# Kernel optimization log

Hardware: AMD Instinct MI355X
Metric: run time of the kernel (lower is better)

The kernel has to match this reference:

```python
import jax, jax.numpy as jnp
from jax import lax
import numpy as np

D_MODEL = 1024
BATCH = 8
SEQ = 4096
DEPTH = 4

HEAD_DIM = 64
PLE_DIM = 256
D_FF = 4 * D_MODEL
EPS = 1e-6

GDN_WIDTH = D_MODEL // 4
GDN_HEADS = GDN_WIDTH // HEAD_DIM
CONV_WIDTH = 4
GDN_CHUNK = 64

MLSTM_WIDTH = D_MODEL // 4
MLSTM_HEADS = MLSTM_WIDTH // HEAD_DIM
MLSTM_CHUNK = 64
GATE_SOFTCAP = 15.0

SWA_WIDTH = D_MODEL - GDN_WIDTH - MLSTM_WIDTH
SWA_Q_HEADS = SWA_WIDTH // HEAD_DIM
SWA_KV_HEADS = SWA_Q_HEADS // 4
SWA_GROUP = SWA_Q_HEADS // SWA_KV_HEADS
SWA_WINDOW = 128
SWA_BLOCK = 128
ROPE_THETA = 500000.0
ROPE_DIM = HEAD_DIM // 4

MIX_WIDTH = GDN_WIDTH + MLSTM_WIDTH + SWA_WIDTH
IN_SPLITS = (
    GDN_WIDTH, GDN_WIDTH, GDN_WIDTH, GDN_WIDTH, GDN_HEADS, GDN_HEADS,
    MLSTM_WIDTH, MLSTM_WIDTH, MLSTM_WIDTH, MLSTM_WIDTH, MLSTM_HEADS, MLSTM_HEADS,
    SWA_WIDTH, SWA_KV_HEADS * HEAD_DIM, SWA_KV_HEADS * HEAD_DIM,
)
IN_COLS = sum(IN_SPLITS)


def rms_norm(x, g):
    xf = x.astype(jnp.float32)
    y = xf * lax.rsqrt(jnp.mean(xf * xf, axis=-1, keepdims=True) + EPS)
    return (y * g.astype(jnp.float32)).astype(x.dtype)


def split_cols(t, sizes):
    offs = np.cumsum(np.array(sizes))[:-1].tolist()
    return jnp.split(t, offs, axis=-1)


def l2_normalize(x):
    return x * lax.rsqrt(jnp.sum(x * x, axis=-1, keepdims=True) + EPS)


def softcap(x, cap):
    return cap * jnp.tanh(x / cap)


def causal_depthwise_conv(x, w):
    K = w.shape[0]
    seq = x.shape[1]
    xp = jnp.pad(x, ((0, 0), (K - 1, 0), (0, 0)))
    out = xp[:, 0:seq] * w[0]
    for j in range(1, K):
        out = out + xp[:, j:j + seq] * w[j]
    return out


def to_chunked_heads(t, n_heads, chunk):
    bsz, seq, _ = t.shape
    return t.reshape(bsz, seq // chunk, chunk, n_heads, -1).transpose(0, 3, 1, 2, 4)


def to_chunked_gates(t, chunk):
    bsz, seq, n_heads = t.shape
    return t.reshape(bsz, seq // chunk, chunk, n_heads).transpose(0, 3, 1, 2)


def from_scan_heads(o):
    n, bsz, h, c, d = o.shape
    return o.transpose(1, 0, 3, 2, 4).reshape(bsz, n * c, h, d)


def rope_tables(positions):
    inv_freq = ROPE_THETA ** (-jnp.arange(0, ROPE_DIM, 2, dtype=jnp.float32) / ROPE_DIM)
    ang = positions.astype(jnp.float32)[..., None] * inv_freq
    return jnp.cos(ang), jnp.sin(ang)


def apply_partial_rope(x, cos, sin):
    half = ROPE_DIM // 2
    cos = cos.astype(x.dtype)
    sin = sin.astype(x.dtype)
    x1 = x[..., :half]
    x2 = x[..., half:ROPE_DIM]
    return jnp.concatenate([x1 * cos - x2 * sin, x2 * cos + x1 * sin, x[..., ROPE_DIM:]], axis=-1)


def gated_delta_net(q, k, v, z, beta_pre, a_pre, conv_w, a_log, dt_bias, norm_w):
    bsz, seq, _ = q.shape
    H, D, C = GDN_HEADS, HEAD_DIM, GDN_CHUNK
    f32 = jnp.float32
    qkv = jax.nn.silu(causal_depthwise_conv(jnp.concatenate([q, k, v], axis=-1), conv_w).astype(f32))
    q, k, v = (to_chunked_heads(t, H, C) for t in jnp.split(qkv, 3, axis=-1))
    q = l2_normalize(q) * (D ** -0.5)
    k = l2_normalize(k)
    beta = to_chunked_gates(jax.nn.sigmoid(beta_pre.astype(f32)), C)
    g = -jnp.exp(a_log.astype(f32)) * jax.nn.softplus(a_pre.astype(f32) + dt_bias.astype(f32))
    gc = jnp.cumsum(to_chunked_gates(g, C), axis=-1)
    causal = jnp.tril(jnp.ones((C, C), dtype=bool))
    strict = jnp.tril(jnp.ones((C, C), dtype=bool), -1)
    decay = jnp.exp(jnp.where(causal, gc[..., :, None] - gc[..., None, :], -jnp.inf))
    k_beta = k * beta[..., None]
    kk = jnp.einsum('bhncd,bhnsd->bhncs', k_beta, k) * decay
    lhs = jnp.eye(C, dtype=f32) + jnp.where(strict, kk, 0.0)
    rhs = jnp.concatenate([v * beta[..., None], k_beta * jnp.exp(gc)[..., None]], axis=-1)
    u, w = jnp.split(lax.linalg.triangular_solve(lhs, rhs, left_side=True, lower=True), 2, axis=-1)
    qk = jnp.einsum('bhncd,bhnsd->bhncs', q, k) * decay
    q_dec = q * jnp.exp(gc)[..., None]
    g_last = gc[..., -1]
    k_dec = k * jnp.exp(g_last[..., None] - gc)[..., None]

    def step(state, xs):
        u_c, w_c, qk_c, qd_c, kd_c, gl_c = xs
        v_new = u_c - jnp.einsum('bhcd,bhde->bhce', w_c, state)
        o = jnp.einsum('bhcd,bhde->bhce', qd_c, state) + jnp.einsum('bhcs,bhse->bhce', qk_c, v_new)
        state = state * jnp.exp(gl_c)[..., None, None] + jnp.einsum('bhcd,bhce->bhde', kd_c, v_new)
        return state, o

    xs = tuple(jnp.moveaxis(t, 2, 0) for t in (u, w, qk, q_dec, k_dec, g_last))
    _, o = lax.scan(step, jnp.zeros((bsz, H, D, D), f32), xs)
    o = from_scan_heads(o)
    o = rms_norm(o, norm_w) * jax.nn.silu(z.astype(f32).reshape(bsz, seq, H, D))
    return o.reshape(bsz, seq, H * D)


def mlstm(q, k, v, o_pre, i_pre, f_pre, i_bias, f_bias, norm_w):
    bsz, seq, _ = q.shape
    H, D, L = MLSTM_HEADS, HEAD_DIM, MLSTM_CHUNK
    f32 = jnp.float32
    q = to_chunked_heads(q.astype(f32), H, L)
    k = to_chunked_heads(k.astype(f32), H, L) * (D ** -0.5)
    v = to_chunked_heads(v.astype(f32), H, L)
    ig = to_chunked_gates(softcap(i_pre.astype(f32) + i_bias.astype(f32), GATE_SOFTCAP), L)
    lf = to_chunked_gates(jax.nn.log_sigmoid(softcap(f_pre.astype(f32) + f_bias.astype(f32), GATE_SOFTCAP)), L)
    b = jnp.cumsum(lf, axis=-1)
    causal = jnp.tril(jnp.ones((L, L), dtype=bool))
    dmat = jnp.where(causal, b[..., :, None] - b[..., None, :] + ig[..., None, :], -jnp.inf)
    m_intra = jnp.max(dmat, axis=-1)
    qk = jnp.einsum('bhnld,bhnsd->bhnls', q, k) * jnp.exp(dmat - m_intra[..., None])
    num_intra = jnp.einsum('bhnls,bhnse->bhnle', qk, v)
    den_intra = jnp.sum(qk, axis=-1)
    w_end = b[..., -1:] - b + ig
    m_chunk = jnp.max(w_end, axis=-1)
    e_end = jnp.exp(w_end - m_chunk[..., None])
    c_chunk = jnp.einsum('bhnl,bhnld,bhnle->bhnde', e_end, k, v)
    n_chunk = jnp.einsum('bhnl,bhnld->bhnd', e_end, k)
    b_last = b[..., -1]

    def step(carry, xs):
        c, n, m = carry
        q_c, b_c, mi_c, num_c, den_c, bl_c, mc_c, cc_c, nc_c = xs
        a = b_c + m[..., None]
        m_t = jnp.maximum(a, mi_c)
        s_inter = jnp.exp(a - m_t)
        s_intra = jnp.exp(mi_c - m_t)
        num = s_inter[..., None] * jnp.einsum('bhld,bhde->bhle', q_c, c) + s_intra[..., None] * num_c
        den = s_inter * jnp.einsum('bhld,bhd->bhl', q_c, n) + s_intra * den_c
        h = num / jnp.maximum(jnp.abs(den), jnp.exp(-m_t))[..., None]
        m_new = jnp.maximum(bl_c + m, mc_c)
        s_old = jnp.exp(bl_c + m - m_new)
        s_new = jnp.exp(mc_c - m_new)
        c = s_old[..., None, None] * c + s_new[..., None, None] * cc_c
        n = s_old[..., None] * n + s_new[..., None] * nc_c
        return (c, n, m_new), h

    xs = tuple(jnp.moveaxis(t, 2, 0) for t in (q, b, m_intra, num_intra, den_intra, b_last, m_chunk, c_chunk, n_chunk))
    init = (jnp.zeros((bsz, H, D, D), f32), jnp.zeros((bsz, H, D), f32), jnp.zeros((bsz, H), f32))
    _, h = lax.scan(step, init, xs)
    h = rms_norm(from_scan_heads(h), norm_w.reshape(H, D))
    h = h * jax.nn.sigmoid(o_pre.astype(f32).reshape(bsz, seq, H, D))
    return h.reshape(bsz, seq, H * D)


def sliding_window_attention(q, k, v, sinks, cos, sin):
    bsz, seq, _ = q.shape
    Hkv, G, D, T = SWA_KV_HEADS, SWA_GROUP, HEAD_DIM, SWA_BLOCK
    NB = seq // T
    q = apply_partial_rope(q.reshape(bsz, seq, Hkv, G, D), cos[:, :, None, None, :], sin[:, :, None, None, :])
    k = apply_partial_rope(k.reshape(bsz, seq, Hkv, D), cos[:, :, None, :], sin[:, :, None, :])
    v = v.reshape(bsz, seq, Hkv, D)
    qb = q.reshape(bsz, NB, T, Hkv, G, D)

    def band(t):
        tb = t.reshape(bsz, NB, T, Hkv, D)
        prev = jnp.pad(tb, ((0, 0), (1, 0), (0, 0), (0, 0), (0, 0)))[:, :-1]
        return jnp.concatenate([prev, tb], axis=2)

    kw, vw = band(k), band(v)
    s = jnp.einsum('bnqhgd,bnkhd->bnhgqk', qb, kw).astype(jnp.float32) * (D ** -0.5)
    qi = jnp.arange(T)[:, None] + T
    ki = jnp.arange(2 * T)[None, :]
    in_window = (ki <= qi) & (ki > qi - SWA_WINDOW)
    has_prev = (jnp.arange(NB) > 0)[:, None, None] | (ki >= T)[None]
    mask = in_window[None] & has_prev
    s = jnp.where(mask[None, :, None, None], s, -jnp.inf)
    sink = jnp.broadcast_to(sinks.astype(jnp.float32).reshape(1, 1, Hkv, G, 1, 1), s.shape[:-1] + (1,))
    probs = jax.nn.softmax(jnp.concatenate([s, sink], axis=-1), axis=-1)[..., :-1]
    out = jnp.einsum('bnhgqk,bnkhd->bnqhgd', probs.astype(v.dtype), vw)
    return out.reshape(bsz, seq, Hkv * G * D)


def setup_inputs(seed: int = 0) -> dict:
    key = jax.random.key(seed)
    ks = jax.random.split(key, 24)
    f32 = jnp.float32

    def nrm(k_, shape, scale):
        return jax.random.normal(k_, shape, f32) * scale

    def gain(k_, shape):
        return 1.0 + 0.02 * jax.random.normal(k_, shape, f32)

    x = jax.random.normal(ks[0], (BATCH, SEQ, D_MODEL), f32)
    p = jax.random.normal(ks[1], (DEPTH, BATCH, SEQ, PLE_DIM), f32)
    offsets = jax.random.randint(ks[2], (BATCH, 1), 0, 1024, dtype=jnp.int32)
    positions = offsets + jnp.arange(SEQ, dtype=jnp.int32)[None, :]
    w_in = nrm(ks[3], (DEPTH, D_MODEL, IN_COLS), D_MODEL ** -0.5)
    conv_w = nrm(ks[4], (DEPTH, CONV_WIDTH, 3 * GDN_WIDTH), CONV_WIDTH ** -0.5)
    gdn_a_log = jnp.log(jax.random.uniform(ks[5], (DEPTH, GDN_HEADS), f32, 1.0, 16.0))
    dt = jnp.exp(jax.random.uniform(ks[6], (DEPTH, GDN_HEADS), f32, np.log(1e-3), np.log(1e-1)))
    gdn_dt_bias = dt + jnp.log(-jnp.expm1(-dt))
    gdn_norm = gain(ks[7], (DEPTH, HEAD_DIM))
    mlstm_i_bias = nrm(ks[8], (DEPTH, MLSTM_HEADS), 0.1)
    mlstm_f_bias = jax.random.uniform(ks[9], (DEPTH, MLSTM_HEADS), f32, 3.0, 6.0)
    mlstm_norm = gain(ks[10], (DEPTH, MLSTM_WIDTH))
    attn_sinks = nrm(ks[11], (DEPTH, SWA_Q_HEADS), 0.5)
    w_out = nrm(ks[12], (DEPTH, MIX_WIDTH, D_MODEL), MIX_WIDTH ** -0.5)
    norm_mix = gain(ks[13], (DEPTH, D_MODEL))
    norm_mlp = gain(ks[14], (DEPTH, D_MODEL))
# ... rest of the reference not shown
```

## Files before the change

kernel.hip:

```cpp
#include <hip/hip_runtime.h>
#include <hip/hip_cooperative_groups.h>
#include <cstdio>
#include <cstdint>
#include <cmath>
namespace pg8 {
#define PG8_LAS __attribute__((address_space(3)))
typedef unsigned short bf16_t;
typedef short bf16x8 __attribute__((ext_vector_type(8)));
typedef float f32x4 __attribute__((ext_vector_type(4)));
typedef unsigned u32x4 __attribute__((ext_vector_type(4)));
constexpr int BM = 256, BK = 64, HALF = 128, HTB = HALF * BK * 2  , STAGE_BYTES = 8 * HTB, NXCD = 8, WGM = 8;

__host__ __device__ __forceinline__ int lds_byte(int r, int c) { const int st = (r >> 4) * 2 + (c >> 5), rr = r & 15, cc = c & 31, ob = rr * 64 + cc * 2; return st * 1024 + (ob ^ (((ob >> 9) & 1) << 5)); }
__host__ __device__ __forceinline__ void stage_rc(int b, int& R, int& C) { const int st = b / 1024, sb = b % 1024, swz = sb ^ (((sb >> 9) & 1) << 5); R = (st >> 1) * 16 + swz / 64; C = (st & 1) * 32 + (swz % 64) / 2; }
__host__ __device__ __forceinline__ int perm32(int rho) { const int n = rho >> 4, i = rho & 15; return 8 * (i >> 2) + 4 * n + (i & 3); }

struct Unit { int pm, pn; };
struct Gemm { const bf16_t* A; const bf16_t* Bt; int M, N, K; };

struct StaticOrder {
    int nM, nN, nwg, G, c;
    __host__ __device__ void init(int M, int N, int G_, int c_) { nM = M / BM; nN = N / BM; nwg = nM * nN; G = G_; c = c_; }
    __host__ __device__ bool next(int i, Unit& u) const {
        const long L = (long)i * G + c; if (L >= nwg) return false;
// ... 8 lines not shown

__device__ __forceinline__ unsigned cvt_pk_bf16(float lo, float hi) { unsigned r; asm volatile("v_cvt_pk_bf16_f32 %0, %1, %2" : "=v"(r) : "v"(lo), "v"(hi)); return r; }
typedef unsigned u32x2 __attribute__((ext_vector_type(2)));
constexpr float RMS_EPS = 1e-6f;
__device__ __forceinline__ float row_rstd(const float* ssq, int row) {
    const f32x4* p = (const f32x4*)(ssq + (size_t)row * 16);
    const f32x4 a = p[0], b = p[1], c = p[2], d = p[3];
    const float s = ((a[0] + a[1]) + (a[2] + a[3])) + ((b[0] + b[1]) + (b[2] + b[3])) + ((c[0] + c[1]) + (c[2] + c[3])) + ((d[0] + d[1]) + (d[2] + d[3]));
    return __builtin_amdgcn_rsqf(s * (1.0f / 1024.0f) + RMS_EPS);
}
struct RstdOrder : StaticOrder {
    const float* ssq; int need; int wave_id; PG8_LAS float* slots; mutable int cnt;
    __device__ __forceinline__ void a_ready(const Unit& u) const {
        if (need) {
            int ln; asm volatile("v_mbcnt_lo_u32_b32 %0, -1, 0\n\tv_mbcnt_hi_u32_b32 %0, -1, %0" : "=v"(ln));
            const int t = wave_id * 64 + ln;
            if (t < 256) slots[(cnt & 1) * 256 + t] = row_rstd(ssq, u.pm * BM + t);
        }
        ++cnt;
    }
};
struct EpiAny {
    static constexpr bool PERM = true, AFTER_DRAIN = false;
    int mode; float* ssq_out; const float* base; float* xout; bf16_t* ob; const bf16_t* pp; float* gates; const PG8_LAS float* rslots; mutable int cnt;
    __device__ __forceinline__ void operator()(const f32x4 (&acc)[2][2][4][2], const Unit& u, int wr, int wc, int fr, int fq) const {
        const int row0 = u.pm * BM + wr * 64 + fr; const int col0 = u.pn * BM + wc * 32 + 8 * fq;
        float rsv[2][4];
        if (mode != 2 && mode != 3) { const PG8_LAS float* rl = rslots + (cnt & 1) * 256 + wr * 64 + fr;
#pragma unroll
            for (int ai = 0; ai < 2; ++ai)
#pragma unroll
                for (int m = 0; m < 4; ++m) rsv[ai][m] = rl[ai * HALF + m * 16]; }
        else {
#pragma unroll
            for (int ai = 0; ai < 2; ++ai)
#pragma unroll
                for (int m = 0; m < 4; ++m) rsv[ai][m] = 1.f; }
        ++cnt;
        if (mode <= 2) {
            const int ld = mode == 0 ? 2816 : mode == 1 ? 4096 : 1024;
            if (mode != 0 || u.pn < 11) {
#pragma unroll
                for (int ai = 0; ai < 2; ++ai)
#pragma unroll
                    for (int m = 0; m < 4; ++m) { const int row = row0 + ai * HALF + m * 16; const float rs = rsv[ai][m]; bf16_t* rowp = ob + (size_t)row * ld + col0;
#pragma unroll
                        for (int bj = 0; bj < 2; ++bj) { f32x4 v0 = acc[ai][bj][m][0] * rs, v1 = acc[ai][bj][m][1] * rs;
                            if (mode == 1) {
#pragma unroll
                                for (int e = 0; e < 4; ++e) { const float a = fmaxf(v0[e], 0.f), b = fmaxf(v1[e], 0.f); v0[e] = a * a; v1[e] = b * b; } }
                            u32x4 w; w.x = cvt_pk_bf16(v0[0], v0[1]); w.y = cvt_pk_bf16(v0[2], v0[3]); w.z = cvt_pk_bf16(v1[0], v1[1]); w.w = cvt_pk_bf16(v1[2], v1[3]);
                            *(u32x4*)(rowp + bj * HALF) = w; }
                        if (m & 1) asm volatile("" ::: "memory"); }
            } else if (wc == 0 && fq < 2) {
#pragma unroll
                for (int ai = 0; ai < 2; ++ai)
#pragma unroll
                    for (int m = 0; m < 4; ++m) { const int row = row0 + ai * HALF + m * 16; const float rs = rsv[ai][m]; float* gp = gates + (size_t)row * 16 + 8 * fq;
                        *(f32x4*)(gp) = acc[ai][0][m][0] * rs; *(f32x4*)(gp + 4) = acc[ai][0][m][1] * rs; }
            }
        } else {
#pragma unroll
            for (int ap = 0; ap < 4; ++ap) { const int ai = ap >> 1, mb = (ap & 1) * 2;
                f32x4 bv[2][2][2]; u32x4 pw[2][2];
#pragma unroll
                for (int mi = 0; mi < 2; ++mi) { const size_t off = (size_t)(row0 + ai * HALF + (mb + mi) * 16) * 1024 + col0;
#pragma unroll
                    for (int bj = 0; bj < 2; ++bj) { bv[mi][bj][0] = *(const f32x4*)(base + off + bj * HALF); bv[mi][bj][1] = *(const f32x4*)(base + off + bj * HALF + 4);
                        if (mode == 4) pw[mi][bj] = *(const u32x4*)(pp + off + bj * HALF); else pw[mi][bj] = (u32x4){0u, 0u, 0u, 0u}; } }
                asm volatile("" ::: "memory");
#pragma unroll
                for (int mi = 0; mi < 2; ++mi) { const int m = mb + mi; const int row = row0 + ai * HALF + m * 16; const size_t off = (size_t)row * 1024 + col0; const float rs = rsv[ai][m];
                    float s = 0.f;
#pragma unroll
                    for (int bj = 0; bj < 2; ++bj) {
                        f32x4 a0 = acc[ai][bj][m][0], a1 = acc[ai][bj][m][1];
                        if (mode == 4) { const u32x4 q = pw[mi][bj];
                            const f32x4 p0 = (f32x4){__uint_as_float(q.x << 16), __uint_as_float(q.x & 0xffff0000u), __uint_as_float(q.y << 16), __uint_as_float(q.y & 0xffff0000u)}, p1 = (f32x4){__uint_as_float(q.z << 16), __uint_as_float(q.z & 0xffff0000u), __uint_as_float(q.w << 16), __uint_as_float(q.w & 0xffff0000u)};
#pragma unroll
                            for (int e = 0; e < 4; ++e) { a0[e] = p0[e] * __builtin_amdgcn_rcpf(1.0f + __expf(-a0[e] * rs)); a1[e] = p1[e] * __builtin_amdgcn_rcpf(1.0f + __expf(-a1[e] * rs)); } }
                        const f32x4 o0 = bv[mi][bj][0] + a0, o1 = bv[mi][bj][1] + a1;
                        *(f32x4*)(xout + off + bj * HALF) = o0; *(f32x4*)(xout + off + bj * HALF + 4) = o1;
                        u32x4 w; w.x = cvt_pk_bf16(o0[0], o0[1]); w.y = cvt_pk_bf16(o0[2], o0[3]); w.z = cvt_pk_bf16(o1[0], o1[1]); w.w = cvt_pk_bf16(o1[2], o1[3]);
                        *(u32x4*)(ob + off + bj * HALF) = w;
                        s += ((o0[0] * o0[0] + o0[1] * o0[1]) + (o0[2] * o0[2] + o0[3] * o0[3])) + ((o1[0] * o1[0] + o1[1] * o1[1]) + (o1[2] * o1[2] + o1[3] * o1[3])); }
                    s += __int_as_float(__builtin_amdgcn_ds_bpermute(((fq ^ 1) * 16 + fr) << 2, __float_as_int(s))); s += __int_as_float(__builtin_amdgcn_ds_bpermute(((fq ^ 2) * 16 + fr) << 2, __float_as_int(s)));
                    if (fq == 0) ssq_out[(size_t)row * 16 + u.pn * 4 + wc] = s; }
                asm volatile("" ::: "memory");
            }
        }
    }
};

template <class Epi, class Sched, bool ALIGN_EPI = false, bool SP2 = false>
__device__ __forceinline__ void gemm_phase(PG8_LAS unsigned char* lds, const Gemm g, const Sched& S, const Epi& E, int wave_id) {
    int tid_; asm volatile("v_mbcnt_lo_u32_b32 %0, -1, 0\n\tv_mbcnt_hi_u32_b32 %0, -1, %0" : "=v"(tid_)); tid_ += wave_id * 64; const int tid = tid_, wid = __builtin_amdgcn_readfirstlane(tid >> 6), lane = tid & 63, wr = wid >> 2, wc = wid & 3, fr = lane & 15, fq = lane >> 4;
    const int K = g.K, nt = K / BK;
    unsigned voffA[2], voffB[2];
#pragma unroll
    for (int i = 0; i < 2; ++i) { int R, C; stage_rc(tid * 16 + i * 8192, R, C); const int Rb = Epi::PERM ? ((R & ~31) + perm32(R & 31)) : R;
        voffA[i] = (unsigned)(R * K + C) * 2u; voffB[i] = (unsigned)(Rb * K + C) * 2u; }
    const size_t kstep = (size_t)(BK * 2);
    const size_t hstep = (size_t)HALF * K * 2;
    const size_t tstep = 2 * hstep;
    const unsigned ldsw = (unsigned)wid * 1024u;
    const int aoff = lds_byte(wr * 64 + fr, fq * 8), boff = lds_byte(wc * 32 + fr, fq * 8);
#define PG8_SA(b, h) (((b) * 2 + (h)) * HTB)
// ... 105 lines not shown

namespace cg = cooperative_groups;
#define LAS __attribute__((address_space(3)))
typedef unsigned short bf16;
typedef float f32x4 __attribute__((ext_vector_type(4)));
typedef float f32x16 __attribute__((ext_vector_type(16)));
typedef short bf16x8 __attribute__((ext_vector_type(8)));
typedef short s16x4 __attribute__((ext_vector_type(4)));
typedef unsigned u32x4 __attribute__((ext_vector_type(4)));
typedef unsigned u32x2 __attribute__((ext_vector_type(2)));

constexpr int NWAVES = 8, NTHR = 512;
constexpr int BATCH = 8, SEQ = 4096, DM = 1024, M = BATCH * SEQ, NL = 4, FF = 4096, PLE = 256;
constexpr int NPROJ = 2816, NPAD = 3072, INC = 2832;
constexpr float EPS = 1e-6f;
constexpr int LDS_BYTES = 147456;
constexpr int PF_D = 4;
constexpr int REP_MIX = 1, REP_G = 1, REP_BAR = 1, REP_P1 = 1, REP_P2 = 2, REP_P3 = 1;

constexpr size_t MiB = 1u << 20;
constexpr size_t W_LAYER = 27 * MiB;
constexpr size_t WO_IN = 0, WO_OUT = 6 * MiB, WO_UP = 8 * MiB, WO_DOWN = 16 * MiB, WO_G = 24 * MiB, WO_P = 26 * MiB;
constexpr size_t WS_W = 0;
constexpr size_t WS_XB = 108 * MiB;
constexpr size_t WS_SSQ = 172 * MiB;
constexpr size_t WS_ROPE = 178 * MiB;
constexpr size_t WS_GATES = 180 * MiB;
constexpr size_t WS_PB = 182 * MiB;
constexpr size_t WS_QKVC = 198 * MiB;
constexpr size_t WS_BIG = 246 * MiB;
constexpr size_t WS_MISC = 502 * MiB;
constexpr size_t WS_END = 503 * MiB;
constexpr size_t WS_MLB = WS_XB;
constexpr int GU_W = 0, GU_QD = 4096, GU_KD = 8192, GU_U = 12288, GU_QK = 16384, GU_STRIDE = 19456;
constexpr int GDN_NA = 1724;
constexpr int WAVE_LDS = 18432;
constexpr int MU_QB = 0, MU_PT = 4096, MU_KW = 8192, MU_VB = 12288, MU_STRIDE = 16384;

struct Args { const void* in[21]; float* out; unsigned char* ws; };

struct Frame {
    LAS unsigned char* lds;
    int tid, lane, wave, G, gw, ngw;
};
typedef const __attribute__((address_space(4))) void* kptr_t;
__device__ __forceinline__ const void* karg(int i) {
// ... 73 lines not shown
        if (r < I_IN) { transpose_item<1>(L_w_in + (size_t)l * DM * INC, DM, INC, (bf16*)(wb + WO_IN), L_norm_mix + l * DM, scr, r / 96, r % 96, F.lane); continue; } r -= I_IN;
        if (r < I_OUT) { transpose_item<0>(L_w_out + (size_t)l * DM * DM, DM, DM, (bf16*)(wb + WO_OUT), nullptr, scr, r / 32, r % 32, F.lane); continue; } r -= I_OUT;
        if (r < I_UP) { transpose_item<0>(L_w_up + (size_t)l * DM * FF, DM, FF, (bf16*)(wb + WO_UP), L_norm_mlp + l * DM, scr, r / 128, r % 128, F.lane); continue; } r -= I_UP;
        if (r < I_DOWN) { transpose_item<0>(L_w_down + (size_t)l * FF * DM, FF, DM, (bf16*)(wb + WO_DOWN), nullptr, scr, r / 32, r % 32, F.lane); continue; } r -= I_DOWN;
        if (r < I_G) { transpose_item<0>(L_w_g + (size_t)l * DM * DM, DM, DM, (bf16*)(wb + WO_G), L_norm_ple + l * DM, scr, r / 32, r % 32, F.lane); continue; } r -= I_G;
        transpose_item<0>(L_w_p + (size_t)l * PLE * DM, PLE, DM, (bf16*)(wb + WO_P), nullptr, scr, r / 32, r % 32, F.lane);
    }
}
__device__ __forceinline__ void p0_prologue(const Frame& F_in) {
    const Frame F = relaunder(F_in);
    unsigned char* const L_ws = WSP; const float* const L_in_x = IN_F(0); const int* const L_in_pos = (const int*)karg(2);
    bf16* const L_XB = (bf16*)(L_ws + WS_XB); float* const L_SSQ = (float*)(L_ws + WS_SSQ); float* const L_ROPE = (float*)(L_ws + WS_ROPE);
    for (int m0 = F.gw; m0 < M; m0 += 2 * F.ngw) {
        f32x4 v[2][4];
#pragma unroll
        for (int q = 0; q < 2; ++q) { const f32x4* xr = (const f32x4*)(L_in_x + (size_t)(m0 + q * F.ngw) * DM) + F.lane;
#pragma unroll
            for (int j = 0; j < 4; ++j) v[q][j] = xr[64 * j]; }
#pragma unroll
        for (int q = 0; q < 2; ++q) { const int m = m0 + q * F.ngw; float s = 0.f;
            unsigned long long* o8 = (unsigned long long*)(L_XB + (size_t)m * DM) + F.lane;
#pragma unroll
            for (int j = 0; j < 4; ++j) { const f32x4 w = v[q][j]; s += (w[0] * w[0] + w[1] * w[1]) + (w[2] * w[2] + w[3] * w[3]);
                o8[64 * j] = (unsigned long long)pk2(w[0], w[1]) | ((unsigned long long)pk2(w[2], w[3]) << 32); }
            s = wave_sum(s, F.lane);
            if (F.lane < 16) L_SSQ[(size_t)m * 16 + F.lane] = (F.lane == 0) ? s : 0.f; }
    }
    for (int i = F.gw * 64 + F.lane; i < M * 8; i += F.ngw * 64) {
        const int t = i >> 3, j = i & 7;
        const float inv = (float)exp(-(double)(2 * j) / 16.0 * 13.122363377404328);
        const float ang = (float)L_in_pos[t] * inv;
        const double a = (double)ang; const double rev = a * 0.15915494309189535; const double fr = rev - floor(rev + 0.5);
        const float rad = (float)(fr * 6.283185307179586);
        L_ROPE[i] = cosf(rad); L_ROPE[(size_t)M * 8 + i] = sinf(rad);
    }
}

#define MFMA16(a, b, c) __builtin_amdgcn_mfma_f32_16x16x32_bf16((a), (b), (c), 0, 0, 0)
__device__ __forceinline__ int kperm(int ks, int g, int j) { return 32 * ks + 16 * (j >> 2) + 4 * g + (j & 3); }
__device__ __forceinline__ bf16x8 pack_tiles(const f32x4& a, const f32x4& b) { u32x4 w; w.x = pk2(a[0], a[1]); w.y = pk2(a[2], a[3]); w.z = pk2(b[0], b[1]); w.w = pk2(b[2], b[3]); return __builtin_bit_cast(bf16x8, w); }

__device__ __forceinline__ bf16* gdn_ubuf(unsigned char* ws, int unit) {
    return unit < GDN_NA ? (bf16*)(ws + WS_PB) + (size_t)unit * GU_STRIDE : (bf16*)(ws + WS_BIG + 240 * MiB) + (size_t)(unit - GDN_NA) * GU_STRIDE;
}
__device__ __forceinline__ int qk_idx(int tt, int ks) { return tt < 2 ? tt : 2 + (tt - 2) * 2 + ks; }
__device__ __forceinline__ bf16x8 conv8(const bf16* PROJ, size_t tok, int sp, int ch0, const f32x4 (&w)[4][2]) {
    float a[8];
// ... 257 lines not shown
        for (int tt = 0; tt < 4; ++tt) {
            f32x4 o = (f32x4){0.f, 0.f, 0.f, 0.f};
            o = MFMA16(QD[tt * 2], SB0, o); o = MFMA16(QD[tt * 2 + 1], SB1, o);
            QD[tt * 2] = *(const bf16x8*)(un + GU_QD + (tt * 2) * 512); QD[tt * 2 + 1] = *(const bf16x8*)(un + GU_QD + (tt * 2 + 1) * 512);
            o = MFMA16(QK[qk_idx(tt, 0)], VB0, o); QK[qk_idx(tt, 0)] = *(const bf16x8*)(un + GU_QK + qk_idx(tt, 0) * 512);
            if (tt >= 2) { o = MFMA16(QK[qk_idx(tt, 1)], VB1, o); QK[qk_idx(tt, 1)] = *(const bf16x8*)(un + GU_QK + qk_idx(tt, 1) * 512); }
#pragma unroll
            for (int r = 0; r < 4; ++r) PROJ[(t0 + 16 * tt + 4 * g + r) * NPROJ + 512 + h * 64 + 16 * sl + e] = (bf16)f2bf(o[r]);
        }
#pragma unroll
        for (int dt = 0; dt < 4; ++dt) { f32x4 c = St[dt] * cgl; c = MFMA16(KD[dt * 2], VB0, c); c = MFMA16(KD[dt * 2 + 1], VB1, c); St[dt] = c;
            KD[dt * 2] = *(const bf16x8*)(un + GU_KD + (dt * 2) * 512); KD[dt * 2 + 1] = *(const bf16x8*)(un + GU_KD + (dt * 2 + 1) * 512); }
    }
}

__device__ __forceinline__ void mlstm_prep(const Frame& F_in, int l) {
    const Frame F = relaunder(F_in);
    unsigned char* const L_ws = WSP; const float* const L_i_bias = IN_F(8); const float* const L_f_bias = IN_F(9);
    const bf16* const PROJ = (const bf16*)(L_ws + WS_BIG); const float* const GATES = (const float*)(L_ws + WS_GATES); float* const FL = (float*)(L_ws + WS_MISC);
    LAS float* bvec = (LAS float*)(F.lds + F.wave * WAVE_LDS); LAS float* avec = bvec + 64;
    const int g = F.lane >> 4, m = F.lane & 15;
    for (int unit = F.gw; unit < 2048; unit += F.ngw) {
        const int h = (unit >> 6) & 3; const size_t t0 = (size_t)(unit >> 8) * SEQ + (size_t)(unit & 63) * 64;
        bf16* const ub = (bf16*)(L_ws + WS_MLB) + (size_t)unit * MU_STRIDE;
        float bl;
        {
            const float* gr = GATES + (t0 + F.lane) * 16;
            const float iv = 15.0f * tanhf((gr[8 + h] + L_i_bias[l * 4 + h]) * (1.0f / 15.0f));
            const float c = 15.0f * tanhf((gr[12 + h] + L_f_bias[l * 4 + h]) * (1.0f / 15.0f));
            float bs = -softplusf_(-c);
#pragma unroll
            for (int o = 1; o < 64; o <<= 1) { const float t = xshfl(bs, F.lane >= o ? F.lane - o : F.lane); if (F.lane >= o) bs += t; }
            bl = __int_as_float(__builtin_amdgcn_readlane(__float_as_int(bs), 63));
            bvec[F.lane] = bs; avec[F.lane] = iv - bs;
        }
        LDS_WAIT(); asm volatile("" ::: "memory");
        const bf16* qrow = PROJ + (t0 + m) * NPROJ + 1024 + h * 64;
        bf16x8 FQ[4][2], FK[4][2];
#pragma unroll
        for (int mt = 0; mt < 4; ++mt)
#pragma unroll
            for (int ks = 0; ks < 2; ++ks) { FQ[mt][ks] = *(const bf16x8*)(qrow + (size_t)(16 * mt) * NPROJ + 32 * ks + 8 * g); FK[mt][ks] = *(const bf16x8*)(qrow + (size_t)(16 * mt) * NPROJ + 256 + 32 * ks + 8 * g); }
#pragma unroll
        for (int tt = 0; tt < 4; ++tt) {
            const float bt = bvec[16 * tt + m];
#pragma unroll
            for (int ks = 0; ks < 2; ++ks) {
// ... 35 lines not shown
#pragma unroll
                for (int j = 0; j < 8; ++j) kv[j] = bf2f(kcol[(size_t)(16 * (j >> 2) + (j & 3)) * NPROJ + 16 * dt]) * fac[j];
                u32x4 ow; ow.x = pk2(kv[0], kv[1]); ow.y = pk2(kv[2], kv[3]); ow.z = pk2(kv[4], kv[5]); ow.w = pk2(kv[6], kv[7]);
                *(u32x4*)(ub + MU_KW + ((dt * 2 + ks) * 64 + F.lane) * 8) = ow;
            }
#pragma unroll
            for (int sl = 0; sl < 4; ++sl) {
                unsigned short vv[8];
#pragma unroll
                for (int j = 0; j < 8; ++j) vv[j] = kcol[(size_t)(16 * (j >> 2) + (j & 3)) * NPROJ + 256 + 16 * sl];
                u32x4 ow; ow.x = vv[0] | ((unsigned)vv[1] << 16); ow.y = vv[2] | ((unsigned)vv[3] << 16); ow.z = vv[4] | ((unsigned)vv[5] << 16); ow.w = vv[6] | ((unsigned)vv[7] << 16);
                *(u32x4*)(ub + MU_VB + ((sl * 2 + ks) * 64 + F.lane) * 8) = ow;
            }
        }
        if (F.lane == 0) FL[unit] = __expf(bl);
        LDS_WAIT(); asm volatile("" ::: "memory");
    }
}
__device__ __forceinline__ void mlstm_scan(const Frame& F_in, int task) {
    const Frame F = relaunder(F_in);
    unsigned char* const L_ws = WSP; bf16* const PROJ = (bf16*)(L_ws + WS_BIG); float* const GATES = (float*)(L_ws + WS_GATES); const float* const FL = (const float*)(L_ws + WS_MISC);
    const int bh = task / 5, sl = task % 5;
    const int b = bh >> 2, h = bh & 3;
    const bf16* ub0 = (const bf16*)(L_ws + WS_MLB) + (size_t)(b * 256 + h * 64) * MU_STRIDE; const bf16* ub = ub0 + F.lane * 8;
    const u32x4 ones = (u32x4){0x3f803f80u, 0x3f803f80u, 0x3f803f80u, 0x3f803f80u};
    f32x4 Ct[4];
#pragma unroll
    for (int i = 0; i < 4; ++i) Ct[i] = (f32x4){0.f, 0.f, 0.f, 0.f};
    bf16x8 QB[8], PT[8], KW[8], VB[2], VN[2]; float fl; unsigned pA = 0, pB = 0, pC = 0, pD = 0;
#define ML_VB(dst, n_) do { const bf16* u_ = ub + (size_t)(n_) * MU_STRIDE; if (sl < 4) { dst[0] = *(const bf16x8*)(u_ + MU_VB + (sl * 2) * 512); dst[1] = *(const bf16x8*)(u_ + MU_VB + (sl * 2 + 1) * 512); } else { dst[0] = __builtin_bit_cast(bf16x8, ones); dst[1] = dst[0]; } } while (0)
#pragma unroll
    for (int f = 0; f < 8; ++f) { QB[f] = *(const bf16x8*)(ub + MU_QB + f * 512); PT[f] = *(const bf16x8*)(ub + MU_PT + f * 512); KW[f] = *(const bf16x8*)(ub + MU_KW + f * 512); }
    int vz = 0; asm volatile("" : "+v"(vz)); ML_VB(VB, 0); fl = FL[b * 256 + h * 64 + vz];
#pragma unroll 1
    for (int n = 0; n < 64; ++n) {
        const int nn = n < 63 ? n + 1 : 63;
        int ln_ = F.lane; asm volatile("" : "+v"(ln_)); const int g = ln_ >> 4, e = ln_ & 15;
        const bf16* un = ub0 + ln_ * 8 + (size_t)nn * MU_STRIDE;
        const float cfl = fl; fl = FL[b * 256 + h * 64 + nn + vz];
        ML_VB(VN, nn);
        const bf16x8 CB0 = pack_tiles(Ct[0], Ct[1]), CB1 = pack_tiles(Ct[2], Ct[3]);
        const size_t t0 = (size_t)b * SEQ + (size_t)n * 64;
#pragma unroll
        for (int tt = 0; tt < 4; ++tt) {
            f32x4 o = (f32x4){0.f, 0.f, 0.f, 0.f};
            o = MFMA16(QB[tt * 2], CB0, o); o = MFMA16(QB[tt * 2 + 1], CB1, o); o = MFMA16(PT[tt * 2], VB[0], o); o = MFMA16(PT[tt * 2 + 1], VB[1], o);
            QB[tt * 2] = *(const bf16x8*)(un + MU_QB + (tt * 2) * 512); QB[tt * 2 + 1] = *(const bf16x8*)(un + MU_QB + (tt * 2 + 1) * 512);
// ... 175 lines not shown
                        u32x4 pw;
#pragma unroll
                        for (int i = 0; i < 4; ++i) pw[i] = pk2(sc[kb][8 * s + 2 * i], sc[kb][8 * s + 2 * i + 1]);
                        const LAS bf16* vb = Vt + (db * 32 + r) * 264 + q0 + 32 * kb + 16 * s + 4 * h;
                        const s16x4 lo = *(const LAS s16x4*)vb, hi = *(const LAS s16x4*)(vb + 8);
                        const bf16x8 vf = __builtin_shufflevector(lo, hi, 0, 1, 2, 3, 4, 5, 6, 7);
                        a = __builtin_amdgcn_mfma_f32_32x32x16_bf16(vf, __builtin_bit_cast(bf16x8, pw), a, 0, 0, 0);
                    }
                o[db] = a;
            }
            bf16* yp = L_Y + (size_t)qtok * DM + 512 + qh * 64;
#pragma unroll
            for (int db = 0; db < 2; ++db)
#pragma unroll
                for (int gg = 0; gg < 4; ++gg) { u32x2 w; w.x = pk2(o[db][4 * gg] * inv, o[db][4 * gg + 1] * inv); w.y = pk2(o[db][4 * gg + 2] * inv, o[db][4 * gg + 3] * inv);
                    *(u32x2*)(yp + db * 32 + 8 * gg + 4 * h) = w; }
        }
    }
    __syncthreads();
}

__device__ __forceinline__ void final_norm(const Frame& F_in) {
    const Frame F = relaunder(F_in);
    float* const L_out = OUTP; const float* const L_norm_final = IN_F(20);
    for (int m0 = F.gw; m0 < M; m0 += 2 * F.ngw) {
        f32x4 v[2][4]; const f32x4* gr = (const f32x4*)L_norm_final + F.lane;
#pragma unroll
        for (int q = 0; q < 2; ++q) { const f32x4* xr = (const f32x4*)(L_out + (size_t)(m0 + q * F.ngw) * DM) + F.lane;
#pragma unroll
            for (int j = 0; j < 4; ++j) v[q][j] = xr[64 * j]; }
#pragma unroll
        for (int q = 0; q < 2; ++q) { f32x4* xr = (f32x4*)(L_out + (size_t)(m0 + q * F.ngw) * DM) + F.lane; float s = 0.f;
#pragma unroll
            for (int j = 0; j < 4; ++j) s += (v[q][j][0] * v[q][j][0] + v[q][j][1] * v[q][j][1]) + (v[q][j][2] * v[q][j][2] + v[q][j][3] * v[q][j][3]);
            const float rs = __builtin_amdgcn_rsqf(wave_sum(s, F.lane) * (1.0f / DM) + EPS);
#pragma unroll
            for (int j = 0; j < 4; ++j) xr[64 * j] = v[q][j] * rs * gr[64 * j]; }
    }
}

#define RLX_AGENT __ATOMIC_RELAXED, __HIP_MEMORY_SCOPE_AGENT
#define XB_TMO      128
#define XB_XCNT(j)  (256  + 64 * (j))
#define XB_XSUB(j)  (1280 + 64 * (j))
#define XB_XGEN(j)  (2304 + 64 * (j))
#define XB_TOP      3328
#define XB_TOPGEN   3392
#define XCD_BAR_WORDS 3456
#define XB_SPIN_CAP (1u << 18)

__device__ __forceinline__ unsigned xb_ld(unsigned* p)              { return __hip_atomic_load(p, __ATOMIC_RELAXED, __HIP_MEMORY_SCOPE_AGENT); }
__device__ __forceinline__ unsigned xb_add(unsigned* p, unsigned v) { return __hip_atomic_fetch_add(p, v, __ATOMIC_RELAXED, __HIP_MEMORY_SCOPE_AGENT); }
__device__ __forceinline__ unsigned xb_xcc_id() { return (unsigned)__builtin_amdgcn_s_getreg((3 << 11) | 20) & 0xFu; }
// ... 78 lines not shown
    for (int l = 0; l < NL; ++l) {
#pragma unroll 1
        for (int op = 0; op < 6; ++op) {
            if (op == 1) {
                gbar(F, xb);
                gdn_prep(F, l);
                mlstm_prep(F, l);
                swa_phase(F, l, 0);
                gbar(F, xb);
                {
                    int c = (int)blockIdx.x; asm volatile("" : "+s"(c));
                    if (F.wave == 0) {
                        if (c < 128) gdn_scan(F, ((c & 7) + 8 * (c >> 5)) * 4 + ((c >> 3) & 3));
                        else { const int q = c - 128, j = q >> 3; mlstm_scan(F, ((q & 7) + 8 * (j / 5)) * 5 + (j % 5)); }
                    } else if (F.wave == 2 && c < 32) { const int q = 128 + c, j = q >> 3; mlstm_scan(F, ((q & 7) + 8 * (j / 5)) * 5 + (j % 5)); }
                    else if (F.wave >= 4 && l + 1 < NL) convert_weights(F, l + 1, c * 4 + (F.wave - 4), F.G * 4);
                }
                gbar(F, xb);
                m2_post(F, l);
            }
            if (op != 5 && (l | op) != 0) gbar(F, xb);
            unsigned char* const ws = WSP; unsigned char* const wb = ws + WS_W + (size_t)(l & 1) * W_LAYER; float* const outp = OUTP;
            float* const ssq0 = (float*)(ws + WS_SSQ); float* const ssq1 = ssq0 + (size_t)M * 16; float* const ssq2 = ssq0 + (size_t)2 * M * 16;
            bf16* const xb = (bf16*)(ws + WS_XB); unsigned char* const big = ws + WS_BIG;
            pg8::Gemm g; pg8::EpiAny E; g.M = M;
            bf16* const xalt = (bf16*)(big + 192 * MiB);
            const float* ssq_in = ssq0; E.rslots = (const LAS float*)(F.lds + 131072); E.cnt = 0; E.ssq_out = ssq0; E.base = outp; E.xout = outp; E.ob = xb; E.pp = (const bf16*)big; E.gates = (float*)(ws + WS_GATES);
            if (op == 0)      { g.A = l == 0 ? xb : xalt; g.Bt = (const bf16*)(wb + WO_IN); g.N = NPAD; g.K = DM; E.mode = 0; ssq_in = ssq0; E.ob = (bf16*)big; }
            else if (op == 1) { g.A = (const bf16*)(big + 176 * MiB); g.Bt = (const bf16*)(wb + WO_OUT); g.N = DM; g.K = DM; E.mode = 3; E.ssq_out = ssq1; if (l == 0) E.base = IN_F(0); }
            else if (op == 2) { g.A = xb; g.Bt = (const bf16*)(wb + WO_UP); g.N = FF; g.K = DM; E.mode = 1; ssq_in = ssq1; E.ob = (bf16*)big; }
            else if (op == 3) { g.A = (const bf16*)big; g.Bt = (const bf16*)(wb + WO_DOWN); g.N = DM; g.K = FF; E.mode = 3; E.ssq_out = ssq2; }
            else if (op == 4) { g.A = (const bf16*)(ws + WS_PB); g.Bt = (const bf16*)(wb + WO_P); g.N = DM; g.K = PLE; E.mode = 2; E.ob = (bf16*)big; }
            else              { g.A = xb; g.Bt = (const bf16*)(wb + WO_G); g.N = DM; g.K = DM; E.mode = 4; ssq_in = ssq2; E.ssq_out = ssq0; E.ob = xalt; }
            pg8::RstdOrder S; S.init(M, g.N, F.G, (int)blockIdx.x); S.ssq = ssq_in; S.need = (E.mode != 2 && E.mode != 3); S.wave_id = F.wave; S.slots = (LAS float*)(F.lds + 131072); S.cnt = 0;
#pragma unroll 1
            for (int rep = 0; rep < ((op == 0 || op == 2) ? REP_G : 1); ++rep)
            pg8::gemm_phase<pg8::EpiAny, pg8::RstdOrder, true, true>(F.lds, g, S, E, F.wave);
        }
    }
    gbar(F, xb);
    final_norm(F);
}

extern "C" void kernel_launch(void* const* d_in, const int* in_sizes, int n_in, void* d_out, int out_size, void* d_ws, size_t ws_size, hipStream_t stream) {
    static int grid = 0;
    if (grid == 0) {
        if (n_in != 21 || out_size != M * DM || ws_size < WS_END) { fprintf(stderr, "kernel_launch: unexpected shapes (n_in %d out %d ws %zu)\n", n_in, out_size, ws_size); grid = -1; return; }
        int dev = 0, cus = 0, per_cu = 0;
        hipGetDevice(&dev); hipDeviceGetAttribute(&cus, hipDeviceAttributeMultiprocessorCount, dev);
        hipFuncSetAttribute((const void*)hybrid_fwd, hipFuncAttributeMaxDynamicSharedMemorySize, LDS_BYTES + 64);
        hipOccupancyMaxActiveBlocksPerMultiprocessor(&per_cu, (const void*)hybrid_fwd, NTHR, LDS_BYTES + 64);
        (void)hipGetLastError();
        if (per_cu < 1) per_cu = 1;
        grid = cus;
        fprintf(stderr, "kernel_launch: cus %d per_cu %d grid %d ws %zu\n", cus, per_cu, grid, ws_size);
    }
// ... 10 lines not shown
```

Baseline: 5.546 ms.

## Store residual stream as bf16 high part plus bf8 residual instead of f32

The f32 residual stream read and written in every residual epilogue is replaced by the existing bf16 copy plus a bf8 low-order correction stored in a new workspace region. Residual adds reconstruct an approximate f32 value from these two parts, and the final norm reads from them, so per-row residual traffic drops from 8 bytes to 3. The bf16 buffers now ping-pong between workspace and the spare half of the output buffer, and the mLSTM scratch also moves into the output buffer. The trade-off is reduced residual precision (about bf16 plus 8 bits of error correction) and reuse of the output buffer as scratch space.

```diff
diff --git a/kernel.hip b/kernel.hip
--- a/kernel.hip
+++ b/kernel.hip
@@ -54,7 +54,7 @@
 };
 struct EpiAny {
     static constexpr bool PERM = true, AFTER_DRAIN = false;
-    int mode; float* ssq_out; const float* base; float* xout; bf16_t* ob; const bf16_t* pp; float* gates; const PG8_LAS float* rslots; mutable int cnt;
+    int mode; float* ssq_out; const bf16_t* bhi; unsigned char* xl; bf16_t* ob; const bf16_t* pp; float* gates; const PG8_LAS float* rslots; mutable int cnt;
     __device__ __forceinline__ void operator()(const f32x4 (&acc)[2][2][4][2], const Unit& u, int wr, int wc, int fr, int fq) const {
         const int row0 = u.pm * BM + wr * 64 + fr; const int col0 = u.pn * BM + wc * 32 + 8 * fq;
         float rsv[2][4];
@@ -94,11 +94,11 @@
         } else {
 #pragma unroll
             for (int ap = 0; ap < 4; ++ap) { const int ai = ap >> 1, mb = (ap & 1) * 2;
-                f32x4 bv[2][2][2]; u32x4 pw[2][2];
+                u32x4 hw[2][2], pw[2][2]; u32x2 lw[2][2];
 #pragma unroll
                 for (int mi = 0; mi < 2; ++mi) { const size_t off = (size_t)(row0 + ai * HALF + (mb + mi) * 16) * 1024 + col0;
 #pragma unroll
-                    for (int bj = 0; bj < 2; ++bj) { bv[mi][bj][0] = *(const f32x4*)(base + off + bj * HALF); bv[mi][bj][1] = *(const f32x4*)(base + off + bj * HALF + 4);
+                    for (int bj = 0; bj < 2; ++bj) { hw[mi][bj] = *(const u32x4*)(bhi + off + bj * HALF); lw[mi][bj] = *(const u32x2*)(xl + off + bj * HALF);
                         if (mode == 4) pw[mi][bj] = *(const u32x4*)(pp + off + bj * HALF); else pw[mi][bj] = (u32x4){0u, 0u, 0u, 0u}; } }
                 asm volatile("" ::: "memory");
 #pragma unroll
@@ -111,10 +111,20 @@
                             const f32x4 p0 = (f32x4){__uint_as_float(q.x << 16), __uint_as_float(q.x & 0xffff0000u), __uint_as_float(q.y << 16), __uint_as_float(q.y & 0xffff0000u)}, p1 = (f32x4){__uint_as_float(q.z << 16), __uint_as_float(q.z & 0xffff0000u), __uint_as_float(q.w << 16), __uint_as_float(q.w & 0xffff0000u)};
 #pragma unroll
                             for (int e = 0; e < 4; ++e) { a0[e] = p0[e] * __builtin_amdgcn_rcpf(1.0f + __expf(-a0[e] * rs)); a1[e] = p1[e] * __builtin_amdgcn_rcpf(1.0f + __expf(-a1[e] * rs)); } }
-                        const f32x4 o0 = bv[mi][bj][0] + a0, o1 = bv[mi][bj][1] + a1;
-                        *(f32x4*)(xout + off + bj * HALF) = o0; *(f32x4*)(xout + off + bj * HALF + 4) = o1;
+                        const u32x4 h = hw[mi][bj]; const u32x2 lo8 = lw[mi][bj];
+                        f32x4 o0 = (f32x4){__uint_as_float(h.x << 16), __uint_as_float(h.x & 0xffff0000u), __uint_as_float(h.y << 16), __uint_as_float(h.y & 0xffff0000u)};
+                        f32x4 o1 = (f32x4){__uint_as_float(h.z << 16), __uint_as_float(h.z & 0xffff0000u), __uint_as_float(h.w << 16), __uint_as_float(h.w & 0xffff0000u)};
+                        o0 += (f32x4){__builtin_amdgcn_cvt_f32_bf8((int)lo8.x, 0), __builtin_amdgcn_cvt_f32_bf8((int)lo8.x, 1), __builtin_amdgcn_cvt_f32_bf8((int)lo8.x, 2), __builtin_amdgcn_cvt_f32_bf8((int)lo8.x, 3)};
+                        o1 += (f32x4){__builtin_amdgcn_cvt_f32_bf8((int)lo8.y, 0), __builtin_amdgcn_cvt_f32_bf8((int)lo8.y, 1), __builtin_amdgcn_cvt_f32_bf8((int)lo8.y, 2), __builtin_amdgcn_cvt_f32_bf8((int)lo8.y, 3)};
+                        o0 += a0; o1 += a1;
                         u32x4 w; w.x = cvt_pk_bf16(o0[0], o0[1]); w.y = cvt_pk_bf16(o0[2], o0[3]); w.z = cvt_pk_bf16(o1[0], o1[1]); w.w = cvt_pk_bf16(o1[2], o1[3]);
                         *(u32x4*)(ob + off + bj * HALF) = w;
+                        const f32x4 r0 = o0 - (f32x4){__uint_as_float(w.x << 16), __uint_as_float(w.x & 0xffff0000u), __uint_as_float(w.y << 16), __uint_as_float(w.y & 0xffff0000u)};
+                        const f32x4 r1 = o1 - (f32x4){__uint_as_float(w.z << 16), __uint_as_float(w.z & 0xffff0000u), __uint_as_float(w.w << 16), __uint_as_float(w.w & 0xffff0000u)};
+                        u32x2 lq; int t0_ = __builtin_amdgcn_cvt_pk_bf8_f32(r0[0], r0[1], 0, false); t0_ = __builtin_amdgcn_cvt_pk_bf8_f32(r0[2], r0[3], t0_, true);
+                        int t1_ = __builtin_amdgcn_cvt_pk_bf8_f32(r1[0], r1[1], 0, false); t1_ = __builtin_amdgcn_cvt_pk_bf8_f32(r1[2], r1[3], t1_, true);
+                        lq.x = (unsigned)t0_; lq.y = (unsigned)t1_;
+                        *(u32x2*)(xl + off + bj * HALF) = lq;
                         s += ((o0[0] * o0[0] + o0[1] * o0[1]) + (o0[2] * o0[2] + o0[3] * o0[3])) + ((o1[0] * o1[0] + o1[1] * o1[1]) + (o1[2] * o1[2] + o1[3] * o1[3])); }
                     s += __int_as_float(__builtin_amdgcn_ds_bpermute(((fq ^ 1) * 16 + fr) << 2, __float_as_int(s))); s += __int_as_float(__builtin_amdgcn_ds_bpermute(((fq ^ 2) * 16 + fr) << 2, __float_as_int(s)));
                     if (fq == 0) ssq_out[(size_t)row * 16 + u.pn * 4 + wc] = s; }
@@ -266,6 +276,7 @@
 constexpr size_t W_LAYER = 27 * MiB;
 constexpr size_t WO_IN = 0, WO_OUT = 6 * MiB, WO_UP = 8 * MiB, WO_DOWN = 16 * MiB, WO_G = 24 * MiB, WO_P = 26 * MiB;
 constexpr size_t WS_W = 0;
+constexpr size_t WS_XL = 54 * MiB;
 constexpr size_t WS_XB = 108 * MiB;
 constexpr size_t WS_SSQ = 172 * MiB;
 constexpr size_t WS_ROPE = 178 * MiB;
@@ -385,7 +396,10 @@
             unsigned long long* o8 = (unsigned long long*)(L_XB + (size_t)m * DM) + F.lane;
 #pragma unroll
             for (int j = 0; j < 4; ++j) { const f32x4 w = v[q][j]; s += (w[0] * w[0] + w[1] * w[1]) + (w[2] * w[2] + w[3] * w[3]);
-                o8[64 * j] = (unsigned long long)pk2(w[0], w[1]) | ((unsigned long long)pk2(w[2], w[3]) << 32); }
+                const unsigned h0 = pk2(w[0], w[1]), h1 = pk2(w[2], w[3]);
+                o8[64 * j] = (unsigned long long)h0 | ((unsigned long long)h1 << 32);
+                int lq = __builtin_amdgcn_cvt_pk_bf8_f32(w[0] - lo_bf(h0), w[1] - hi_bf(h0), 0, false); lq = __builtin_amdgcn_cvt_pk_bf8_f32(w[2] - lo_bf(h1), w[3] - hi_bf(h1), lq, true);
+                ((unsigned*)(L_ws + WS_XL + (size_t)m * DM))[64 * j + F.lane] = (unsigned)lq; }
             s = wave_sum(s, F.lane);
             if (F.lane < 16) L_SSQ[(size_t)m * 16 + F.lane] = (F.lane == 0) ? s : 0.f; }
     }
@@ -689,7 +703,7 @@
     const int g = F.lane >> 4, m = F.lane & 15;
     for (int unit = F.gw; unit < 2048; unit += F.ngw) {
         const int h = (unit >> 6) & 3; const size_t t0 = (size_t)(unit >> 8) * SEQ + (size_t)(unit & 63) * 64;
-        bf16* const ub = (bf16*)(L_ws + WS_MLB) + (size_t)unit * MU_STRIDE;
+        bf16* const ub = (bf16*)OUTP + (size_t)unit * MU_STRIDE;
         float bl;
         {
             const float* gr = GATES + (t0 + F.lane) * 16;
@@ -771,7 +785,7 @@
     unsigned char* const L_ws = WSP; bf16* const PROJ = (bf16*)(L_ws + WS_BIG); float* const GATES = (float*)(L_ws + WS_GATES); const float* const FL = (const float*)(L_ws + WS_MISC);
     const int bh = task / 5, sl = task % 5;
     const int b = bh >> 2, h = bh & 3;
-    const bf16* ub0 = (const bf16*)(L_ws + WS_MLB) + (size_t)(b * 256 + h * 64) * MU_STRIDE; const bf16* ub = ub0 + F.lane * 8;
+    const bf16* ub0 = (const bf16*)OUTP + (size_t)(b * 256 + h * 64) * MU_STRIDE; const bf16* ub = ub0 + F.lane * 8;
     const u32x4 ones = (u32x4){0x3f803f80u, 0x3f803f80u, 0x3f803f80u, 0x3f803f80u};
     f32x4 Ct[4];
 #pragma unroll
@@ -993,13 +1007,15 @@
 
 __device__ __forceinline__ void final_norm(const Frame& F_in) {
     const Frame F = relaunder(F_in);
-    float* const L_out = OUTP; const float* const L_norm_final = IN_F(20);
+    float* const L_out = OUTP; const float* const L_norm_final = IN_F(20); unsigned char* const L_ws = WSP;
+    const bf16* const XH = (const bf16*)(L_ws + WS_XB); const unsigned* const XLw = (const unsigned*)(L_ws + WS_XL);
     for (int m0 = F.gw; m0 < M; m0 += 2 * F.ngw) {
         f32x4 v[2][4]; const f32x4* gr = (const f32x4*)L_norm_final + F.lane;
 #pragma unroll
-        for (int q = 0; q < 2; ++q) { const f32x4* xr = (const f32x4*)(L_out + (size_t)(m0 + q * F.ngw) * DM) + F.lane;
-#pragma unroll
-            for (int j = 0; j < 4; ++j) v[q][j] = xr[64 * j]; }
+        for (int q = 0; q < 2; ++q) { const u32x2* xr = (const u32x2*)(XH + (size_t)(m0 + q * F.ngw) * DM) + F.lane; const unsigned* lr = XLw + (size_t)(m0 + q * F.ngw) * (DM / 4) + F.lane;
+#pragma unroll
+            for (int j = 0; j < 4; ++j) { const u32x2 h = xr[64 * j]; const int lo = (int)lr[64 * j];
+                v[q][j] = (f32x4){lo_bf(h.x) + __builtin_amdgcn_cvt_f32_bf8(lo, 0), hi_bf(h.x) + __builtin_amdgcn_cvt_f32_bf8(lo, 1), lo_bf(h.y) + __builtin_amdgcn_cvt_f32_bf8(lo, 2), hi_bf(h.y) + __builtin_amdgcn_cvt_f32_bf8(lo, 3)}; } }
 #pragma unroll
         for (int q = 0; q < 2; ++q) { f32x4* xr = (f32x4*)(L_out + (size_t)(m0 + q * F.ngw) * DM) + F.lane; float s = 0.f;
 #pragma unroll
@@ -1124,16 +1140,17 @@
             if (op != 5 && (l | op) != 0) gbar(F, xb);
             unsigned char* const ws = WSP; unsigned char* const wb = ws + WS_W + (size_t)(l & 1) * W_LAYER; float* const outp = OUTP;
             float* const ssq0 = (float*)(ws + WS_SSQ); float* const ssq1 = ssq0 + (size_t)M * 16; float* const ssq2 = ssq0 + (size_t)2 * M * 16;
-            bf16* const xb = (bf16*)(ws + WS_XB); unsigned char* const big = ws + WS_BIG;
+            unsigned char* const big = ws + WS_BIG;
+            bf16* const xws = (bf16*)(ws + WS_XB); bf16* const xo = (bf16*)((unsigned char*)outp + 64 * MiB);
+            bf16* const xb = (l & 1) ? xo : xws; bf16* const xn = (l & 1) ? xws : xo;
             pg8::Gemm g; pg8::EpiAny E; g.M = M;
-            bf16* const xalt = (bf16*)(big + 192 * MiB);
-            const float* ssq_in = ssq0; E.rslots = (const LAS float*)(F.lds + 131072); E.cnt = 0; E.ssq_out = ssq0; E.base = outp; E.xout = outp; E.ob = xb; E.pp = (const bf16*)big; E.gates = (float*)(ws + WS_GATES);
-            if (op == 0)      { g.A = l == 0 ? xb : xalt; g.Bt = (const bf16*)(wb + WO_IN); g.N = NPAD; g.K = DM; E.mode = 0; ssq_in = ssq0; E.ob = (bf16*)big; }
-            else if (op == 1) { g.A = (const bf16*)(big + 176 * MiB); g.Bt = (const bf16*)(wb + WO_OUT); g.N = DM; g.K = DM; E.mode = 3; E.ssq_out = ssq1; if (l == 0) E.base = IN_F(0); }
+            const float* ssq_in = ssq0; E.rslots = (const LAS float*)(F.lds + 131072); E.cnt = 0; E.ssq_out = ssq0; E.bhi = xb; E.xl = ws + WS_XL; E.ob = xb; E.pp = (const bf16*)big; E.gates = (float*)(ws + WS_GATES);
+            if (op == 0)      { g.A = xb; g.Bt = (const bf16*)(wb + WO_IN); g.N = NPAD; g.K = DM; E.mode = 0; ssq_in = ssq0; E.ob = (bf16*)big; }
+            else if (op == 1) { g.A = (const bf16*)(big + 176 * MiB); g.Bt = (const bf16*)(wb + WO_OUT); g.N = DM; g.K = DM; E.mode = 3; E.ssq_out = ssq1; }
             else if (op == 2) { g.A = xb; g.Bt = (const bf16*)(wb + WO_UP); g.N = FF; g.K = DM; E.mode = 1; ssq_in = ssq1; E.ob = (bf16*)big; }
             else if (op == 3) { g.A = (const bf16*)big; g.Bt = (const bf16*)(wb + WO_DOWN); g.N = DM; g.K = FF; E.mode = 3; E.ssq_out = ssq2; }
             else if (op == 4) { g.A = (const bf16*)(ws + WS_PB); g.Bt = (const bf16*)(wb + WO_P); g.N = DM; g.K = PLE; E.mode = 2; E.ob = (bf16*)big; }
-            else              { g.A = xb; g.Bt = (const bf16*)(wb + WO_G); g.N = DM; g.K = DM; E.mode = 4; ssq_in = ssq2; E.ssq_out = ssq0; E.ob = xalt; }
+            else              { g.A = xb; g.Bt = (const bf16*)(wb + WO_G); g.N = DM; g.K = DM; E.mode = 4; ssq_in = ssq2; E.ssq_out = ssq0; E.ob = xn; }
             pg8::RstdOrder S; S.init(M, g.N, F.G, (int)blockIdx.x); S.ssq = ssq_in; S.need = (E.mode != 2 && E.mode != 3); S.wave_id = F.wave; S.slots = (LAS float*)(F.lds + 131072); S.cnt = 0;
 #pragma unroll 1
             for (int rep = 0; rep < ((op == 0 || op == 2) ? REP_G : 1); ++rep)
```

Result: faster. 5.199 ms (-6.3%).
